# Performance work log

Hardware: AMD Instinct MI355X
Metric: run time of the kernel (lower is better)

The kernel has to match this reference:

```python
import math
import jax, jax.numpy as jnp
from jax import lax

D_MODEL = 1024
BATCH = 16
SEQ = 4096
DEPTH = 1
DEC_BATCH = 32
DEC_SEQ = 32
PAST_LEN = 1024

CHUNK = 64
QBLOCK = 128
EPS = 1e-6
NEG_INF = -1e30

A_HEADS = 8
A_HEAD_DIM = 64
A_WIDTH = A_HEADS * A_HEAD_DIM
DECAY_LORA = 64
AAA_LORA = 64
GATE_LORA = 160
A_COLS = 3 * A_WIDTH + DECAY_LORA + AAA_LORA + GATE_LORA
GN_EPS = 64e-5
SPLIT_A = (A_WIDTH, 2 * A_WIDTH, 3 * A_WIDTH, 3 * A_WIDTH + DECAY_LORA,
           3 * A_WIDTH + DECAY_LORA + AAA_LORA)

B_HEADS = 4
B_HEAD_DIM = 64
B_VDIM = 2 * B_HEAD_DIM
B_QK_WIDTH = B_HEADS * 2 * B_HEAD_DIM
B_V_WIDTH = B_HEADS * B_VDIM
B_COLS = 2 * B_QK_WIDTH + B_V_WIDTH

GATE_COLS = 2 * D_MODEL
N_IN = A_COLS + B_COLS + GATE_COLS
SPLIT_IN = (A_COLS, A_COLS + B_QK_WIDTH, A_COLS + 2 * B_QK_WIDTH, A_COLS + B_COLS)

D_FF = ((8 * D_MODEL + 3 * 256 - 1) // (3 * 256)) * 256


def _rmsnorm(x, g):
    xf = x.astype(jnp.float32)
    xf = xf * lax.rsqrt(jnp.mean(xf * xf, axis=-1, keepdims=True) + EPS)
    return (xf * g.astype(jnp.float32)).astype(x.dtype)


def _head_layernorm(y, w, b):
    mu = jnp.mean(y, axis=-1, keepdims=True)
    var = jnp.mean(jnp.square(y - mu), axis=-1, keepdims=True)
    yn = ((y - mu) * lax.rsqrt(var + GN_EPS)).reshape(y.shape[0], y.shape[1], -1)
    return yn * w.astype(jnp.float32) + b.astype(jnp.float32)


def _wkv_scan(r, decay, k, v, kk, b, s0):
    xs = tuple(jnp.moveaxis(z.astype(jnp.float32), 1, 0) for z in (r, decay, k, v, kk, b))

    def step(s, inp):
        r_t, d_t, k_t, v_t, kk_t, b_t = inp
        sa = jnp.einsum('bhvk,bhk->bhv', s, -kk_t)
        s = (s * d_t[:, :, None, :] + sa[..., None] * b_t[:, :, None, :]
             + v_t[..., None] * k_t[:, :, None, :])
        return s, jnp.einsum('bhvk,bhk->bhv', s, r_t)

    s_fin, ys = lax.scan(step, s0.astype(jnp.float32), xs)
    return jnp.moveaxis(ys, 0, 1), s_fin


def _rwkv7(c, shift_prev, s0, mu, w0, w2, a0, a2, g2, k_k, k_a, r_k, ln_w, ln_b):
    bsz, t = c.shape[0], c.shape[1]
    prev = jnp.concatenate([shift_prev.astype(c.dtype), c[:, :-1]], axis=1)
    xs = c + (prev - c) * mu
    r, k, v, wd, ad, gd = jnp.split(xs, SPLIT_A, axis=-1)
    w = -jax.nn.softplus(-(w0 + jnp.tanh(wd) @ w2)) - 0.5
    decay = jnp.exp(-jnp.exp(w.astype(jnp.float32)))
    a = jax.nn.sigmoid(a0 + ad @ a2)
    g = jax.nn.sigmoid(gd) @ g2
    hs = lambda z: z.reshape(bsz, t, A_HEADS, A_HEAD_DIM)
    kk = hs((k * k_k).astype(jnp.float32))
    kk = kk * lax.rsqrt(jnp.maximum(jnp.sum(kk * kk, axis=-1, keepdims=True), 1e-24))
    k = k * (1.0 + (a - 1.0) * k_a)
    r4, k4, v4, a4 = hs(r), hs(k), hs(v), hs(a)
    y, s_fin = _wkv_scan(r4, hs(decay), k4, v4, kk, kk * a4, s0)
    bonus = jnp.sum(r4 * k4 * r_k, axis=-1, keepdims=True) * v4
    y = _head_layernorm(y, ln_w, ln_b) + bonus.reshape(bsz, t, A_WIDTH).astype(jnp.float32)
    return (y * g.astype(jnp.float32)).astype(c.dtype), s_fin.astype(s0.dtype), c[:, -1:]


def _diff_core(q, k, v, lam, mask):
    s = jnp.einsum('bqhnd,bkhnd->bnhqk', q, k).astype(jnp.float32) * (B_HEAD_DIM ** -0.5)
    if mask is not None:
        s = jnp.where(mask, s, NEG_INF)
    p = jax.nn.softmax(s, axis=-1)
    attn = p[:, 0] - lam * p[:, 1]
    return jnp.einsum('bhqk,bkhe->bqhe', attn.astype(v.dtype), v)


def _diff_attn_chunk_causal(q, k, v, lam):
    bsz, t = q.shape[0], q.shape[1]
    nb = t // QBLOCK
    qb = jnp.moveaxis(q.reshape(bsz, nb, QBLOCK, B_HEADS, 2, B_HEAD_DIM), 1, 0)
    key_chunk = jnp.arange(t) // CHUNK

    def one_block(args):
        q_blk, blk = args
        q_chunk = (blk * QBLOCK + jnp.arange(QBLOCK)) // CHUNK
        mask = key_chunk[None, :] <= q_chunk[:, None]
        return _diff_core(q_blk, k, v, lam, mask)

    out = lax.map(one_block, (qb, jnp.arange(nb)))
    return jnp.moveaxis(out, 0, 1).reshape(bsz, t, B_HEADS, B_VDIM)


def _layer(x, shift_prev, s0, k_past, v_past, p, lam_init):
    bsz, t = x.shape[0], x.shape[1]
    h = _rmsnorm(x, p['norm_mix_pre'])
    c = h @ p['w_in']
    c_a, q, k, v, g_in = jnp.split(c, SPLIT_IN, axis=-1)
    y_a, s_new, shift_new = _rwkv7(c_a, shift_prev, s0, p['rwkv_mu'], p['rwkv_w0'], p['rwkv_w2'],
                                   p['rwkv_a0'], p['rwkv_a2'], p['rwkv_g2'], p['rwkv_k_k'],
                                   p['rwkv_k_a'], p['rwkv_r_k'], p['rwkv_ln_w'], p['rwkv_ln_b'])
    q = q.reshape(bsz, t, B_HEADS, 2, B_HEAD_DIM)
    k = k.reshape(bsz, t, B_HEADS, 2, B_HEAD_DIM)
    v = v.reshape(bsz, t, B_HEADS, B_VDIM)
    f32 = jnp.float32
    lam = (jnp.exp(jnp.sum(p['lq1'].astype(f32) * p['lk1'].astype(f32)))
           - jnp.exp(jnp.sum(p['lq2'].astype(f32) * p['lk2'].astype(f32))) + lam_init)
    if k_past is None:
        o = _diff_attn_chunk_causal(q, k, v, lam)
    else:
        k_all = jnp.concatenate([k_past.astype(k.dtype), k], axis=1)
        v_all = jnp.concatenate([v_past.astype(v.dtype), v], axis=1)
        o = _diff_core(q, k_all, v_all, lam, None)
    o = (_rmsnorm(o, p['subln']) * (1.0 - lam_init)).reshape(bsz, t, B_V_WIDTH)
    g_a, g_b = jnp.split(jax.nn.sigmoid(g_in + p['b_gate']), 2, axis=-1)
    mix = g_a * (y_a @ p['w_out_a']) + g_b * (o @ p['w_out_b'])
    x = x + _rmsnorm(mix @ p['w_o'], p['norm_mix_post'])
    u_g, u_v = jnp.split(_rmsnorm(x, p['norm_ffn_pre']) @ p['w_ffn_in'], 2, axis=-1)
    x = x + _rmsnorm((jax.nn.silu(u_g) * u_v) @ p['w_ffn_out'], p['norm_ffn_post'])
    return x, k, v, s_new, shift_new


def _nrm(k, shape, scale):
    return jax.random.normal(k, shape, jnp.float32) * scale


def setup_inputs(seed: int = 0) -> dict:
    key = jax.random.key(seed)
    ks = jax.random.split(key, 40)
    L = DEPTH
    return {
        'x_prompt': _nrm(ks[0], (BATCH, SEQ, D_MODEL), 1.0),
        'x_sample': _nrm(ks[1], (DEC_BATCH, DEC_SEQ, D_MODEL), 1.0),
        'cache_k': _nrm(ks[2], (L, DEC_BATCH, PAST_LEN, B_HEADS, 2, B_HEAD_DIM), 1.0),
        'cache_v': _nrm(ks[3], (L, DEC_BATCH, PAST_LEN, B_HEADS, B_VDIM), 1.0),
        'state_wkv': _nrm(ks[4], (L, DEC_BATCH, A_HEADS, A_HEAD_DIM, A_HEAD_DIM), 1.0),
        'state_shift': _nrm(ks[5], (L, DEC_BATCH, 1, A_COLS), 1.0),
        'norm_mix_pre': 1.0 + _nrm(ks[6], (L, D_MODEL), 0.05),
        'norm_mix_post': 1.0 + _nrm(ks[7], (L, D_MODEL), 0.05),
        'norm_ffn_pre': 1.0 + _nrm(ks[8], (L, D_MODEL), 0.05),
        'norm_ffn_post': 1.0 + _nrm(ks[9], (L, D_MODEL), 0.05),
        'w_in': _nrm(ks[10], (L, D_MODEL, N_IN), D_MODEL ** -0.5),
        'b_gate': _nrm(ks[11], (L, GATE_COLS), 0.1),
        'rwkv_mu': jax.random.uniform(ks[12], (L, A_COLS), jnp.float32, 0.0, 1.0),
        'rwkv_w0': jax.random.uniform(ks[13], (L, A_WIDTH), jnp.float32, -6.0, -1.0),
        'rwkv_w2': _nrm(ks[14], (L, DECAY_LORA, A_WIDTH), 0.5 * DECAY_LORA ** -0.5),
        'rwkv_a0': _nrm(ks[15], (L, A_WIDTH), 0.1),
        'rwkv_a2': _nrm(ks[16], (L, AAA_LORA, A_WIDTH), AAA_LORA ** -0.5),
        'rwkv_g2': _nrm(ks[17], (L, GATE_LORA, A_WIDTH), GATE_LORA ** -0.5),
        'rwkv_k_k': 0.85 + _nrm(ks[18], (L, A_WIDTH), 0.05),
        'rwkv_k_a': 1.0 + _nrm(ks[19], (L, A_WIDTH), 0.05),
        'rwkv_r_k': _nrm(ks[20], (L, A_HEADS, A_HEAD_DIM), 0.1),
        'rwkv_ln_w': 1.0 + _nrm(ks[21], (L, A_WIDTH), 0.05),
        'rwkv_ln_b': _nrm(ks[22], (L, A_WIDTH), 0.05),
        'diff_lq1': _nrm(ks[23], (L, B_HEAD_DIM), 0.1),
        'diff_lk1': _nrm(ks[24], (L, B_HEAD_DIM), 0.1),
        'diff_lq2': _nrm(ks[25], (L, B_HEAD_DIM), 0.1),
        'diff_lk2': _nrm(ks[26], (L, B_HEAD_DIM), 0.1),
        'diff_subln': 1.0 + _nrm(ks[27], (L, B_VDIM), 0.05),
        'w_out_a': _nrm(ks[28], (L, A_WIDTH, D_MODEL), A_WIDTH ** -0.5),
        'w_out_b': _nrm(ks[29], (L, B_V_WIDTH, D_MODEL), B_V_WIDTH ** -0.5),
        'w_o': _nrm(ks[30], (L, D_MODEL, D_MODEL), D_MODEL ** -0.5),
        'w_ffn_in': _nrm(ks[31], (L, D_MODEL, 2 * D_FF), D_MODEL ** -0.5),
        'w_ffn_out': _nrm(ks[32], (L, D_FF, D_MODEL), D_FF ** -0.5),
    }


def reference(x_prompt, x_sample, cache_k, cache_v, state_wkv, state_shift,
              norm_mix_pre, norm_mix_post, norm_ffn_pre, norm_ffn_post, w_in, b_gate,
              rwkv_mu, rwkv_w0, rwkv_w2, rwkv_a0, rwkv_a2, rwkv_g2, rwkv_k_k, rwkv_k_a,
              rwkv_r_k, rwkv_ln_w, rwkv_ln_b, diff_lq1, diff_lk1, diff_lq2, diff_lk2,
              diff_subln, w_out_a, w_out_b, w_o, w_ffn_in, w_ffn_out):
    yp, ys = x_prompt, x_sample
    bsz_p = x_prompt.shape[0]
    kp_l, vp_l, sp_l, hp_l = [], [], [], []
    ks_l, vs_l, ss_l, hs_l = [], [], [], []
    for l in range(DEPTH):
        lam_init = 0.8 - 0.6 * math.exp(-0.3 * l)
        p = dict(norm_mix_pre=norm_mix_pre[l], norm_mix_post=norm_mix_post[l],
                 norm_ffn_pre=norm_ffn_pre[l], norm_ffn_post=norm_ffn_post[l],
                 w_in=w_in[l], b_gate=b_gate[l], rwkv_mu=rwkv_mu[l], rwkv_w0=rwkv_w0[l],
                 rwkv_w2=rwkv_w2[l], rwkv_a0=rwkv_a0[l], rwkv_a2=rwkv_a2[l], rwkv_g2=rwkv_g2[l],
                 rwkv_k_k=rwkv_k_k[l], rwkv_k_a=rwkv_k_a[l], rwkv_r_k=rwkv_r_k[l],
                 rwkv_ln_w=rwkv_ln_w[l], rwkv_ln_b=rwkv_ln_b[l], lq1=diff_lq1[l], lk1=diff_lk1[l],
                 lq2=diff_lq2[l], lk2=diff_lk2[l], subln=diff_subln[l], w_out_a=w_out_a[l],
                 w_out_b=w_out_b[l], w_o=w_o[l], w_ffn_in=w_ffn_in[l], w_ffn_out=w_ffn_out[l])
        shift0 = jnp.zeros((bsz_p, 1, A_COLS), x_prompt.dtype)
        s0 = jnp.zeros((bsz_p, A_HEADS, A_HEAD_DIM, A_HEAD_DIM), x_prompt.dtype)
        yp, kp, vp, sp, hp = _layer(yp, shift0, s0, None, None, p, lam_init)
        ys, kn, vn, sn, hn = _layer(ys, state_shift[l], state_wkv[l], cache_k[l], cache_v[l], p, lam_init)
        kp_l.append(kp); vp_l.append(vp); sp_l.append(sp); hp_l.append(hp)
        ks_l.append(kn); vs_l.append(vn); ss_l.append(sn); hs_l.append(hn)
    return (yp, ys, jnp.stack(kp_l), jnp.stack(vp_l), jnp.stack(sp_l), jnp.stack(hp_l),
            jnp.stack(ks_l), jnp.stack(vs_l), jnp.stack(ss_l), jnp.stack(hs_l))
```

## Files before the change

### kernel.hip

```cpp
#include <hip/hip_runtime.h>
#include <hip/hip_cooperative_groups.h>
#include <cstdio>
#include <cstdint>
namespace cg = cooperative_groups;

typedef unsigned short u16;
typedef __attribute__((ext_vector_type(8))) short bf16x8;
typedef __attribute__((ext_vector_type(4))) float f32x4;

constexpr int TP = 65536, TS = 1024, T = TP + TS;
constexpr int ACOLS = 1824;
constexpr int LKS = 1088;
constexpr int LDS_BYTES = 73728;
constexpr float EPS = 1e-6f;

constexpr size_t OFF_YS = 67108864ull, OFF_KP = 68157440ull, OFF_VP = 101711872ull, OFF_WP = 135266304ull,
                 OFF_SHP = 135790592ull, OFF_KS = 135819776ull, OFF_VS = 136344064ull, OFF_WS = 136868352ull,
                 OFF_SHS = 137916928ull;

constexpr size_t al(size_t x) { return (x + 255) & ~(size_t)255; }
constexpr size_t O_WIN = 0;
constexpr size_t O_WOA = O_WIN + al(5504ull * 1024 * 2);
constexpr size_t O_WOB = O_WOA + al(1024ull * 512 * 2);
constexpr size_t O_WO = O_WOB + al(1024ull * 512 * 2);
// ... 150 lines not shown
    const int lr = tid >> 3, lc = (tid & 7) * 8;
    u16* sA = smem;
    u16* sB = smem + 2 * STG;
    const float* ap = A + (size_t)lr * 1024 + lc;
    const u16* bp = B + (size_t)lr * ldb + lc;
    float4 fa0, fa1, fa2, fa3, fa4, fa5, fa6, fa7;
    uint4 rb0, rb1, rb2, rb3;
#define GX_LOAD(ko)                                                  \
    fa0 = *(const float4*)(ap + (ko));                               \
    fa1 = *(const float4*)(ap + (ko) + 4);                           \
    fa2 = *(const float4*)(ap + 32 * 1024 + (ko));                   \
    fa3 = *(const float4*)(ap + 32 * 1024 + (ko) + 4);               \
    fa4 = *(const float4*)(ap + 64 * 1024 + (ko));                   \
    fa5 = *(const float4*)(ap + 64 * 1024 + (ko) + 4);               \
    fa6 = *(const float4*)(ap + 96 * 1024 + (ko));                   \
    fa7 = *(const float4*)(ap + 96 * 1024 + (ko) + 4);               \
    rb0 = *(const uint4*)(bp + (ko));                                \
    rb1 = *(const uint4*)(bp + (size_t)32 * ldb + (ko));             \
    rb2 = *(const uint4*)(bp + (size_t)64 * ldb + (ko));             \
    rb3 = *(const uint4*)(bp + (size_t)96 * ldb + (ko));
#define PKF(a, b) make_uint4(pk2(a.x, a.y), pk2(a.z, a.w), pk2(b.x, b.y), pk2(b.z, b.w))
#define GX_STORE(bo)                                                 \
    *(uint4*)(sA + (bo) + (lr + 0) * LDT + lc) = PKF(fa0, fa1);      \
    *(uint4*)(sA + (bo) + (lr + 32) * LDT + lc) = PKF(fa2, fa3);     \
    *(uint4*)(sA + (bo) + (lr + 64) * LDT + lc) = PKF(fa4, fa5);     \
    *(uint4*)(sA + (bo) + (lr + 96) * LDT + lc) = PKF(fa6, fa7);     \
    *(uint4*)(sB + (bo) + (lr + 0) * LDT + lc) = rb0;                \
    *(uint4*)(sB + (bo) + (lr + 32) * LDT + lc) = rb1;               \
    *(uint4*)(sB + (bo) + (lr + 64) * LDT + lc) = rb2;               \
    *(uint4*)(sB + (bo) + (lr + 96) * LDT + lc) = rb3;
    GX_LOAD(0)
    GX_STORE(0)
    __syncthreads();
    for (int kt = 0; kt < nkt; ++kt) {
        const int buf = kt & 1;
        if (kt + 1 < nkt) { GX_LOAD((kt + 1) * 64) }
        __builtin_amdgcn_sched_barrier(0);
        const u16* cA = sA + buf * STG + (wm * 64 + l16) * LDT + g * 8;
        const u16* cB = sB + buf * STG + (wn * 64 + l16) * LDT + g * 8;
#pragma unroll
        for (int ks = 0; ks < 2; ++ks) {
            bf16x8 xf[4], wf[4];
#pragma unroll
            for (int i = 0; i < 4; ++i) {
                xf[i] = *(const bf16x8*)(cA + i * 16 * LDT + ks * 32);
                wf[i] = *(const bf16x8*)(cB + i * 16 * LDT + ks * 32);
            }
#pragma unroll
            for (int nt = 0; nt < 4; ++nt)
#pragma unroll
                for (int mt = 0; mt < 4; ++mt) acc[nt][mt] = MFMA(wf[nt], xf[mt], acc[nt][mt]);
        }
        __builtin_amdgcn_sched_barrier(0);
        if (kt + 1 < nkt) { GX_STORE((buf ^ 1) * STG) }
        __syncthreads();
    }
}
__device__ __forceinline__ void zero_acc(f32x4 (&acc)[4][4]) {
#pragma unroll
    for (int i = 0; i < 4; ++i)
#pragma unroll
        for (int j = 0; j < 4; ++j) acc[i][j] = (f32x4){0.f, 0.f, 0.f, 0.f};
}
__device__ __forceinline__ void tile_map(int t, int NT, int& mt, int& nt) {
    const int x = t & 7, u = t >> 3;
    const int gsz = 8 * NT;
    const int g = u / gsz;
    const int w = u - g * gsz;
    const int rows = (g < 8) ? 8 : 1;
    const int q = w / rows;
    mt = x * 65 + g * 8 + (w - q * rows);
    nt = q;
}

__device__ __forceinline__ void tr_tile(const float* __restrict__ in, int R, int C, int ldin, u16* __restrict__ out, int ldout,
                        const float* __restrict__ scale, int r0, int c0, int Cout, bool perm, float* tile) {
    const int tid = threadIdx.x;
    {
        const int tx = tid & 63, ty = tid >> 6;
        const int c = c0 + tx;
        for (int rr = ty; rr < 64; rr += 4) {
            const int r = r0 + rr;
            float v = 0.f;
            if (r < R && c < C) {
                v = in[(size_t)r * ldin + c];
                if (scale) v *= scale[r];
            }
            tile[rr * 65 + tx] = v;
        }
    }
    __syncthreads();
    {
        const int rch = (tid & 7) * 8;
#pragma unroll
        for (int pass = 0; pass < 2; ++pass) {
            const int cc = (tid >> 3) + pass * 32;
            const int c = c0 + cc;
            if (c < Cout && r0 + rch < R) {
                float v[8];
#pragma unroll
                for (int k = 0; k < 8; ++k) v[k] = tile[(rch + k) * 65 + cc];
                int orow = c;
                if (perm) {
                    const int type = c >= 2816 ? 1 : 0;
                    const int j = c - type * 2816;
                    orow = (j >> 4) * 32 + type * 16 + (j & 15);
                }
                uint4 o = make_uint4(pk2(v[0], v[1]), pk2(v[2], v[3]), pk2(v[4], v[5]), pk2(v[6], v[7]));
                *(uint4*)(out + (size_t)orow * ldout + r0 + rch) = o;
            }
        }
    }
    __syncthreads();
}

__device__ __forceinline__ void phase0(const Params& p, unsigned char* smem) {
    float* tile = (float*)smem;
    const int tid = threadIdx.x, lane = tid & 63, wid = tid >> 6;
    unsigned char* ws = p.ws;
    const int G = gridDim.x;
    for (int u = blockIdx.x; u < 8136; u += G) {
        const float* in;
        int R, C, Cout, ldout, tl;
        u16* out;
        const float* scale = nullptr;
        bool perm = false;
        if (u < 1376) { tl = u; in = p.w_in; R = 1024; C = 5408; Cout = 5504; out = (u16*)(ws + O_WIN); ldout = 1024; scale = p.n_mix_pre; }
        else if (u < 1504) { tl = u - 1376; in = p.w_out_a; R = 512; C = 1024; Cout = 1024; out = (u16*)(ws + O_WOA); ldout = 512; }
        else if (u < 1632) { tl = u - 1504; in = p.w_out_b; R = 512; C = 1024; Cout = 1024; out = (u16*)(ws + O_WOB); ldout = 512; }
        else if (u < 1888) { tl = u - 1632; in = p.w_o; R = 1024; C = 1024; Cout = 1024; out = (u16*)(ws + O_WO); ldout = 1024; }
        else if (u < 3296) { tl = u - 1888; in = p.w_ffn_in; R = 1024; C = 5632; Cout = 5632; out = (u16*)(ws + O_WFI); ldout = 1024; scale = p.n_ffn_pre; perm = true; }
        else if (u < 4000) { tl = u - 3296; in = p.w_ffn_out; R = 2816; C = 1024; Cout = 1024; out = (u16*)(ws + O_WFO); ldout = 2816; }
        else if (u < 4008) { tl = u - 4000; in = p.w2; R = 64; C = 512; Cout = 512; out = (u16*)(ws + O_W2); ldout = 64; }
        else if (u < 4016) { tl = u - 4008; in = p.a2; R = 64; C = 512; Cout = 512; out = (u16*)(ws + O_A2); ldout = 64; }
        else if (u < 4040) { tl = u - 4016; in = p.g2; R = 160; C = 512; Cout = 512; out = (u16*)(ws + O_G2); ldout = 160; }
        else {
            tl = u - 4040;
            const int b = tl >> 7;
            tl &= 127;
            in = p.cache_v + (size_t)b * 1024 * 512; R = 1024; C = 512; Cout = 512;
            out = (u16*)(ws + O_VTS) + (size_t)b * 512 * LKS; ldout = LKS;
        }
        const int ctiles = (Cout + 63) >> 6;
        const int rt = tl / ctiles, ct = tl - rt * ctiles;
        tr_tile(in, R, C, C, out, ldout, scale, rt * 64, ct * 64, Cout, perm, tile);
    }
    {
        u16* xb = (u16*)(ws + O_XB);
        float* rs1 = (float*)(ws + O_RS1);
        for (int m = blockIdx.x * 4 + wid; m < T; m += G * 4) {
            const float* xr = (m < TP) ? p.x_prompt + (size_t)m * 1024 : p.x_sample + (size_t)(m - TP) * 1024;
            float ss = 0.f;
#pragma unroll
            for (int i = 0; i < 4; ++i) {
                const float4 v = *(const float4*)(xr + i * 256 + lane * 4);
                ss += v.x * v.x + v.y * v.y + v.z * v.z + v.w * v.w;
                *(uint2*)(xb + (size_t)m * 1024 + i * 256 + lane * 4) = pk4(v.x, v.y, v.z, v.w);
            }
            ss = wave_sum(ss);
            if (lane == 0) rs1[m] = rsqrtf(ss * (1.f / 1024.f) + EPS);
        }
    }
    {
        u16* kS = (u16*)(ws + O_KS);
        const int n8 = 32 * 1024 * 64;
        for (int i = blockIdx.x * 256 + tid; i < n8; i += G * 256) {
            const int b = i >> 16, rem = i & 65535, key = rem >> 6, c8 = rem & 63;
            const float4 v0 = *(const float4*)(p.cache_k + (size_t)i * 8);
            const float4 v1 = *(const float4*)(p.cache_k + (size_t)i * 8 + 4);
            *(uint4*)(kS + ((size_t)b * LKS + key) * 512 + c8 * 8) =
                make_uint4(pk2(v0.x, v0.y), pk2(v0.z, v0.w), pk2(v1.x, v1.y), pk2(v1.z, v1.w));
        }
        for (int i = blockIdx.x * 256 + tid; i < 32 * 32 * 64; i += G * 256) {
            const int b = i >> 11, rem = i & 2047, row = rem >> 6, c8 = rem & 63;
            *(uint4*)(kS + ((size_t)b * LKS + 1056 + row) * 512 + c8 * 8) = make_uint4(0, 0, 0, 0);
        }
        u16* vtS = (u16*)(ws + O_VTS);
        for (int i = blockIdx.x * 256 + tid; i < 32 * 512 * 4; i += G * 256) {
            const int row = i >> 2, c8 = i & 3;
            *(uint4*)(vtS + (size_t)row * LKS + 1056 + c8 * 8) = make_uint4(0, 0, 0, 0);
        }
    }
    {
        u16* cA = (u16*)(ws + O_CA);
        for (int i = blockIdx.x * 256 + tid; i < 48 * ACOLS; i += G * 256) {
            const int s = i / ACOLS, c = i - s * ACOLS;
            float v = 0.f;
            size_t row;
            if (s < 16) row = (size_t)s * 4097;
            else { row = (size_t)16 * 4097 + (size_t)(s - 16) * 33; v = p.state_shift[(size_t)(s - 16) * ACOLS + c]; }
            cA[row * ACOLS + c] = f2bf(v);
        }
        if (blockIdx.x == 0 && tid == 0) {
            float d1 = 0.f, d2 = 0.f;
            for (int i = 0; i < 64; ++i) { d1 += p.lq1[i] * p.lk1[i]; d2 += p.lq2[i] * p.lk2[i]; }
            float* sc = (float*)(ws + O_SCAL);
            sc[0] = __expf(d1) - __expf(d2) + 0.2f;
            for (int i = 1; i < 32; ++i) ((unsigned*)sc)[i] = 0u;
        }
    }
}

__device__ __forceinline__ void phase1(const Params& p, unsigned char* smem) {
    unsigned char* ws = p.ws;
    const u16* xb = (const u16*)(ws + O_XB);
    const u16* W = (const u16*)(ws + O_WIN);
    const float* rs1 = (const float*)(ws + O_RS1);
    u16* cA = (u16*)(ws + O_CA);
    u16* qb = (u16*)(ws + O_QB);
    u16* kP = (u16*)(ws + O_KP);
    u16* kS = (u16*)(ws + O_KS);
    u16* vtP = (u16*)(ws + O_VTP);
    u16* vtS = (u16*)(ws + O_VTS);
    float* out = p.out;
    const int tid = threadIdx.x, lane = tid & 63, wid = tid >> 6, wm = wid >> 1, wn = wid & 1, l16 = lane & 15, g = lane >> 4;
    constexpr int NT = 43;
    u16* gate = (u16*)p.out;
    for (int t = blockIdx.x; t < 520 * NT; t += gridDim.x) {
        int mtile, ntile;
        tile_map(t, NT, mtile, ntile);
        const int m0 = mtile * 128, n0 = ntile * 128;
        f32x4 acc[4][4];
        zero_acc(acc);
        gemm_loop(xb + (size_t)m0 * 1024, 1024, W + (size_t)n0 * 1024, 1024, 16, (u16*)smem, acc);
#pragma unroll
        for (int mt = 0; mt < 4; ++mt) {
            const int m = m0 + wm * 64 + mt * 16 + l16;
            const float rs = rs1[m];
            const bool isP = m < TP;
            int seq, tt;
            if (isP) { seq = m >> 12; tt = m & 4095; }
            else { const int ms = m - TP; seq = 16 + (ms >> 5); tt = ms & 31; }
            const size_t carow = (size_t)m + seq + 1;
            const bool last = isP ? (tt == 4095) : (tt == 31);
#pragma unroll
            for (int nt = 0; nt < 4; ++nt) {
                const int n = n0 + wn * 64 + nt * 16 + g * 4;
                if (n >= 5408) continue;
                f32x4 v = acc[nt][mt];
                v[0] *= rs; v[1] *= rs; v[2] *= rs; v[3] *= rs;
                if (n < 1824) {
                    *(uint2*)(cA + carow * ACOLS + n) = pk4(v[0], v[1], v[2], v[3]);
                    if (last) {
                        float* so = isP ? out + OFF_SHP + (size_t)seq * ACOLS + n : out + OFF_SHS + (size_t)(seq - 16) * ACOLS + n;
                        *(float4*)so = make_float4(v[0], v[1], v[2], v[3]);
                    }
                } else if (n < 2336) {
                    *(uint2*)(qb + (size_t)m * 512 + (n - 1824)) = pk4(v[0], v[1], v[2], v[3]);
                } else if (n < 2848) {
                    const int c = n - 2336;
                    if (isP) {
                        *(uint2*)(kP + (size_t)m * 512 + c) = pk4(v[0], v[1], v[2], v[3]);
                        *(float4*)(out + OFF_KP + (size_t)m * 512 + c) = make_float4(v[0], v[1], v[2], v[3]);
                    } else {
                        *(uint2*)(kS + ((size_t)(seq - 16) * LKS + 1024 + tt) * 512 + c) = pk4(v[0], v[1], v[2], v[3]);
                        *(float4*)(out + OFF_KS + (size_t)(m - TP) * 512 + c) = make_float4(v[0], v[1], v[2], v[3]);
                    }
                } else if (n < 3360) {
                    const int c = n - 2848;
                    if (isP) {
                        *(float4*)(out + OFF_VP + (size_t)m * 512 + c) = make_float4(v[0], v[1], v[2], v[3]);
                        u16* d = vtP + ((size_t)seq * 512 + c) * 4096 + tt;
                        d[0] = f2bf(v[0]); d[4096] = f2bf(v[1]); d[2 * 4096] = f2bf(v[2]); d[3 * 4096] = f2bf(v[3]);
                    } else {
                        *(float4*)(out + OFF_VS + (size_t)(m - TP) * 512 + c) = make_float4(v[0], v[1], v[2], v[3]);
                        u16* d = vtS + ((size_t)(seq - 16) * 512 + c) * LKS + 1024 + tt;
                        d[0] = f2bf(v[0]); d[LKS] = f2bf(v[1]); d[2 * LKS] = f2bf(v[2]); d[3 * LKS] = f2bf(v[3]);
                    }
                } else {
                    const int c = n - 3360;
                    const float4 bg = *(const float4*)(p.b_gate + c);
                    *(uint2*)(gate + (size_t)m * 2048 + c) =
                        pk4(sigmoidf_(v[0] + bg.x), sigmoidf_(v[1] + bg.y), sigmoidf_(v[2] + bg.z), sigmoidf_(v[3] + bg.w));
                }
            }
        }
    }
}

__device__ __forceinline__ void lerp8(const u16* cur, const u16* prv, const float* mu, int col, float (&xs)[8]) {
    const uint4 cu = *(const uint4*)(cur + col);
    const uint4 pv = *(const uint4*)(prv + col);
    const float4 m0 = *(const float4*)(mu + col);
    const float4 m1 = *(const float4*)(mu + col + 4);
    const unsigned cw[4] = {cu.x, cu.y, cu.z, cu.w}, pw[4] = {pv.x, pv.y, pv.z, pv.w};
    const float mm[8] = {m0.x, m0.y, m0.z, m0.w, m1.x, m1.y, m1.z, m1.w};
#pragma unroll
    for (int i = 0; i < 4; ++i) {
        const float c0 = bflo(cw[i]), c1 = bfhi(cw[i]), p0 = bflo(pw[i]), p1 = bfhi(pw[i]);
        xs[2 * i] = c0 + (p0 - c0) * mm[2 * i];
        xs[2 * i + 1] = c1 + (p1 - c1) * mm[2 * i + 1];
    }
}
__device__ __forceinline__ void lerp4(const u16* cur, const u16* prv, const float* mu, int col, float (&xs)[4]) {
    const uint2 cu = *(const uint2*)(cur + col);
    const uint2 pv = *(const uint2*)(prv + col);
    const float4 m0 = *(const float4*)(mu + col);
    float c0 = bflo(cu.x), c1 = bfhi(cu.x), c2 = bflo(cu.y), c3 = bfhi(cu.y);
    xs[0] = c0 + (bflo(pv.x) - c0) * m0.x;
    xs[1] = c1 + (bfhi(pv.x) - c1) * m0.y;
    xs[2] = c2 + (bflo(pv.y) - c2) * m0.z;
    xs[3] = c3 + (bfhi(pv.y) - c3) * m0.w;
}
__device__ __forceinline__ bf16x8 packfrag(const float (&v)[8]) {
    return as_frag(make_uint4(pk2(v[0], v[1]), pk2(v[2], v[3]), pk2(v[4], v[5]), pk2(v[6], v[7])));
}

__device__ __forceinline__ void phase2(const Params& p, unsigned char* smem) {
    unsigned char* ws = p.ws;
    const u16* cA = (const u16*)(ws + O_CA);
    const u16* w2t = (const u16*)(ws + O_W2);
    const u16* a2t = (const u16*)(ws + O_A2);
    const u16* g2t = (const u16*)(ws + O_G2);
    u16* SI = (u16*)(ws + O_SI);
    u16* Gb = (u16*)(ws + O_G);
    float4* rk4 = (float4*)(ws + O_RK);
    const int tid = threadIdx.x, lane = tid & 63, wid = tid >> 6, l16 = lane & 15, g = lane >> 4;
    float* sp = (float*)smem;
    for (int i = tid; i < 1824; i += 256) sp[i] = p.mu[i];
    for (int i = tid; i < 512; i += 256) {
        sp[1824 + i] = p.w0[i]; sp[2336 + i] = p.a0[i]; sp[2848 + i] = p.k_k[i]; sp[3360 + i] = p.k_a[i]; sp[3872 + i] = p.r_k[i];
    }
    __syncthreads();
    for (int u = blockIdx.x; u < T / 64; u += gridDim.x) {
        const int mw = u * 64 + wid * 16;
        const int m = mw + l16;
        const bool isP = mw < TP;
        int seq, tt;
        if (isP) { seq = m >> 12; tt = m & 4095; }
        else { const int ms = m - TP; seq = 16 + (ms >> 5); tt = ms & 31; }
        const u16* cur = cA + ((size_t)m + seq + 1) * ACOLS;
        const u16* prv = cur - ACOLS;
        bf16x8 xw[2], xa[2], xg[5];
#pragma unroll
        for (int s = 0; s < 9; ++s) {
            float xs[8];
            lerp8(cur, prv, sp, 1536 + s * 32 + g * 8, xs);
            if (s < 2) {
#pragma unroll
                for (int i = 0; i < 8; ++i) xs[i] = 1.f - 2.f / (__expf(2.f * xs[i]) + 1.f);
                xw[s] = packfrag(xs);
            } else if (s < 4) {
                xa[s - 2] = packfrag(xs);
            } else {
#pragma unroll
                for (int i = 0; i < 8; ++i) xs[i] = sigmoidf_(xs[i]);
                xg[s - 4] = packfrag(xs);
            }
        }
        for (int h = 0; h < 8; ++h) {
            float kkr[16], av[16];
            float ssq = 0.f, rkacc = 0.f, bracc = 0.f, kracc = 0.f;
            const size_t sirow = isP ? ((size_t)(seq * 8 + h) * 4096 + tt) : ((size_t)128 * 4096 + (size_t)((seq - 16) * 8 + h) * 32 + tt);
            u16* sib = SI + sirow * 384;
#pragma unroll
            for (int nt = 0; nt < 4; ++nt) {
                const int wrow = h * 64 + nt * 16 + l16;
                f32x4 accw = {0.f, 0.f, 0.f, 0.f}, acca = accw, accg = accw;
#pragma unroll
                for (int s = 0; s < 2; ++s) {
                    accw = MFMA(*(const bf16x8*)(w2t + wrow * 64 + s * 32 + g * 8), xw[s], accw);
                    acca = MFMA(*(const bf16x8*)(a2t + wrow * 64 + s * 32 + g * 8), xa[s], acca);
                }
#pragma unroll
                for (int s = 0; s < 5; ++s) accg = MFMA(*(const bf16x8*)(g2t + wrow * 160 + s * 32 + g * 8), xg[s], accg);
                const int ch = h * 64 + nt * 16 + g * 4;
                float xr[4], xk[4], xv[4];
                lerp4(cur, prv, sp, ch, xr);
                lerp4(cur, prv, sp, 512 + ch, xk);
                lerp4(cur, prv, sp, 1024 + ch, xv);
                const float4 w0 = *(const float4*)(sp + 1824 + ch), a0 = *(const float4*)(sp + 2336 + ch), kk4 = *(const float4*)(sp + 2848 + ch),
                             ka4 = *(const float4*)(sp + 3360 + ch), rk4 = *(const float4*)(sp + 3872 + ch);
                const float w0a[4] = {w0.x, w0.y, w0.z, w0.w}, a0a[4] = {a0.x, a0.y, a0.z, a0.w}, kka[4] = {kk4.x, kk4.y, kk4.z, kk4.w},
                            kaa[4] = {ka4.x, ka4.y, ka4.z, ka4.w}, rka[4] = {rk4.x, rk4.y, rk4.z, rk4.w};
                float ev[4], kp[4], dr[4];
#pragma unroll
                for (int r = 0; r < 4; ++r) {
                    const float z = -(w0a[r] + accw[r]);
                    const float sp = (z > 20.f) ? z : __logf(1.f + __expf(z));
                    ev[r] = __expf(-sp - 0.5f);
                    const float a = sigmoidf_(a0a[r] + acca[r]);
                    const float kraw = xk[r] * kka[r];
                    ssq += kraw * kraw;
                    kp[r] = xk[r] * (1.f + (a - 1.f) * kaa[r]);
                    rkacc += xr[r] * kp[r] * rka[r];
                    kracc += xr[r] * kp[r];
                    bracc += kraw * a * xr[r];
                    dr[r] = xr[r] * __expf(-ev[r]);
                    kkr[nt * 4 + r] = kraw;
                    av[nt * 4 + r] = a;
                }
                const int co = nt * 16 + g * 4;
                *(uint2*)(sib + 0 * 64 + co) = pk4(dr[0], dr[1], dr[2], dr[3]);
                *(uint2*)(sib + 1 * 64 + co) = pk4(ev[0], ev[1], ev[2], ev[3]);
                *(uint2*)(sib + 2 * 64 + co) = pk4(kp[0], kp[1], kp[2], kp[3]);
                *(uint2*)(sib + 3 * 64 + co) = pk4(xv[0], xv[1], xv[2], xv[3]);
                *(uint2*)(Gb + (size_t)m * 512 + ch) = pk4(accg[0], accg[1], accg[2], accg[3]);
            }
            ssq = red_g(ssq);
            rkacc = red_g(rkacc);
            bracc = red_g(bracc);
            kracc = red_g(kracc);
            const float inv = rsqrtf(fmaxf(ssq, 1e-24f));
#pragma unroll
            for (int nt = 0; nt < 4; ++nt) {
                const int co = nt * 16 + g * 4;
                float k0 = kkr[nt * 4 + 0] * inv, k1 = kkr[nt * 4 + 1] * inv, k2 = kkr[nt * 4 + 2] * inv, k3 = kkr[nt * 4 + 3] * inv;
                *(uint2*)(sib + 4 * 64 + co) = pk4(k0, k1, k2, k3);
                *(uint2*)(sib + 5 * 64 + co) = pk4(k0 * av[nt * 4 + 0], k1 * av[nt * 4 + 1], k2 * av[nt * 4 + 2], k3 * av[nt * 4 + 3]);
            }
            if (g == 0) rk4[(size_t)m * 8 + h] = make_float4(rkacc, bracc * inv, kracc, 0.f);
        }
    }
}

typedef float v2f __attribute__((ext_vector_type(2)));
__device__ __forceinline__ void scan_item(const Params& p, const u16* __restrict__ si, int nch, const float* __restrict__ s0, float* __restrict__ sout,
                          int m0, int h, int half, unsigned char* smem) {
    float* inb = (float*)smem;
    float* ybuf = (float*)(smem + 49152);
    float* scal = (float*)(smem + 53248);
    unsigned char* ws = p.ws;
    const float4* rk4 = (const float4*)(ws + O_RK);
    u16* yraw = (u16*)(ws + O_YRAW);
    const int tid = threadIdx.x;
    const int vp = tid >> 3, kq = tid & 7;
    const int row = half * 32 + vp;
    v2f S[4];
    if (s0) {
        const float4 a = *(const float4*)(s0 + row * 64 + kq * 8), b = *(const float4*)(s0 + row * 64 + kq * 8 + 4);
        S[0] = (v2f){a.x, a.y}; S[1] = (v2f){a.z, a.w}; S[2] = (v2f){b.x, b.y}; S[3] = (v2f){b.z, b.w};
    } else {
#pragma unroll
        for (int j = 0; j < 4; ++j) S[j] = (v2f){0.f, 0.f};
    }
    uint4 st0, st1, st2;
    float4 sq = make_float4(0.f, 0.f, 0.f, 0.f);
    st0 = *(const uint4*)(si + (0 * 256 + tid) * 8);
    st1 = *(const uint4*)(si + (1 * 256 + tid) * 8);
    st2 = *(const uint4*)(si + (2 * 256 + tid) * 8);
    if (tid < 16) sq = rk4[(m0 + tid) * 8 + h];
#define S_WRITE1(sv, i, buf)                                                                                          \
    {                                                                                                                 \
        const int idx = (i) * 256 + tid;                                                                              \
        const int vec = (idx % 48) >> 3;                                                                              \
        float v[8] = {bflo(sv.x), bfhi(sv.x), bflo(sv.y), bfhi(sv.y), bflo(sv.z), bfhi(sv.z), bflo(sv.w), bfhi(sv.w)}; \
        if (vec == 1) {                                                                                               \
            _Pragma("unroll") for (int k = 0; k < 8; ++k) v[k] = __expf(-v[k]);                                       \
        }                                                                                                             \
        float* d = inb + (buf) * 6144 + idx * 8;                                                                      \
        *(float4*)d = make_float4(v[0], v[1], v[2], v[3]);                                                            \
        *(float4*)(d + 4) = make_float4(v[4], v[5], v[6], v[7]);                                                      \
    }
#define stage_write(buf) S_WRITE1(st0, 0, buf) S_WRITE1(st1, 1, buf) S_WRITE1(st2, 2, buf) if (tid < 16) *(float4*)(scal + (buf) * 64 + tid * 4) = sq;
    stage_write(0)
    __syncthreads();
    for (int c = 0; c < nch; ++c) {
        const int buf = c & 1;
        if (c + 1 < nch) {
            const u16* sn = si + (c + 1) * 6144 + tid * 8;
            st0 = *(const uint4*)(sn);
            st1 = *(const uint4*)(sn + 2048);
            st2 = *(const uint4*)(sn + 4096);
            if (tid < 16) sq = rk4[(m0 + (c + 1) * 16 + tid) * 8 + h];
        }
        const float* cb = inb + buf * 6144;
        const float* cs = scal + buf * 64;
#pragma unroll 2
        for (int tt = 0; tt < 16; ++tt) {
            const float* base = cb + tt * 384;
            v2f kk[4], dr[4], dd[4], bb[4], kv[4];
#define LD8(dst, off)                                                      \
    {                                                                      \
        const float4 q0 = *(const float4*)(base + (off) + kq * 8);         \
        const float4 q1 = *(const float4*)(base + (off) + kq * 8 + 4);     \
        dst[0] = (v2f){q0.x, q0.y}; dst[1] = (v2f){q0.z, q0.w};            \
        dst[2] = (v2f){q1.x, q1.y}; dst[3] = (v2f){q1.z, q1.w};            \
    }
            LD8(kk, 256) LD8(dr, 0) LD8(dd, 64) LD8(bb, 320) LD8(kv, 128)
            const float vv = base[192 + row];
            const float2 brkr = *(const float2*)(cs + tt * 4 + 1);
            v2f a0 = S[0] * kk[0], a1 = S[1] * kk[1], q0 = S[0] * dr[0], q1 = S[1] * dr[1];
            a0 = __builtin_elementwise_fma(S[2], kk[2], a0);
            a1 = __builtin_elementwise_fma(S[3], kk[3], a1);
            q0 = __builtin_elementwise_fma(S[2], dr[2], q0);
            q1 = __builtin_elementwise_fma(S[3], dr[3], q1);
            a0 += a1;
            q0 += q1;
            const float sa = -red8(a0.x + a0.y);
            const float pp = red8(q0.x + q0.y);
            const float y = pp + sa * brkr.x + vv * brkr.y;
            if (kq == 0) ybuf[tt * 32 + vp] = y;
            const v2f sav = (v2f){sa, sa}, vvv = (v2f){vv, vv};
#pragma unroll
            for (int j = 0; j < 4; ++j) S[j] = __builtin_elementwise_fma(S[j], dd[j], __builtin_elementwise_fma(vvv, kv[j], sav * bb[j]));
        }
        __syncthreads();
        {
            const int tt = tid >> 4, e2 = (tid & 15) * 2;
            const float2 y2 = *(const float2*)(ybuf + tt * 32 + e2);
            *(unsigned*)(yraw + (m0 + c * 16 + tt) * 512 + h * 64 + half * 32 + e2) = pk2(y2.x, y2.y);
        }
        if (c + 1 < nch) { stage_write(buf ^ 1) }
        __syncthreads();
    }
    {
        float* d0 = sout + row * 64 + kq * 8;
        *(float4*)d0 = make_float4(S[0].x, S[0].y, S[1].x, S[1].y);
        *(float4*)(d0 + 4) = make_float4(S[2].x, S[2].y, S[3].x, S[3].y);
    }
}

__device__ __forceinline__ void ln_pass(const Params& p) {
    unsigned char* ws = p.ws;
    const u16* yraw = (const u16*)(ws + O_YRAW);
    const u16* Gb = (const u16*)(ws + O_G);
    const u16* SI = (const u16*)(ws + O_SI);
    const float4* rk4 = (const float4*)(ws + O_RK);
    u16* ya = (u16*)(ws + O_YA);
    const int tid = threadIdx.x, cq = (tid & 15) * 4;
    for (int q0 = blockIdx.x * 16; q0 < T * 8; q0 += gridDim.x * 16) {
        const int q = q0 + (tid >> 4);
        const int m = q >> 3, h = q & 7;
        const int e = m * 512 + h * 64 + cq;
        const uint2 yv = *(const uint2*)(yraw + e);
        const float y0 = bflo(yv.x), y1 = bfhi(yv.x), y2 = bflo(yv.y), y3 = bfhi(yv.y);
        const float mean = red16(y0 + y1 + y2 + y3) * (1.f / 64.f);
        const float d0 = y0 - mean, d1 = y1 - mean, d2 = y2 - mean, d3 = y3 - mean;
        const float var = red16(d0 * d0 + d1 * d1 + d2 * d2 + d3 * d3) * (1.f / 64.f);
        const float rstd = rsqrtf(var + 64e-5f);
        const float rkv = rk4[q].x;
        int sirow;
        if (m < TP) sirow = ((m >> 12) * 8 + h) * 4096 + (m & 4095);
        else { const int ms = m - TP; sirow = 128 * 4096 + ((ms >> 5) * 8 + h) * 32 + (ms & 31); }
        const uint2 vq = *(const uint2*)(SI + (size_t)sirow * 384 + 192 + cq);
        const uint2 gg = *(const uint2*)(Gb + e);
        const float4 lw = *(const float4*)(p.ln_w + h * 64 + cq), lb = *(const float4*)(p.ln_b + h * 64 + cq);
        const float o0 = (d0 * rstd * lw.x + lb.x + rkv * bflo(vq.x)) * bflo(gg.x);
        const float o1 = (d1 * rstd * lw.y + lb.y + rkv * bfhi(vq.x)) * bfhi(gg.x);
        const float o2 = (d2 * rstd * lw.z + lb.z + rkv * bflo(vq.y)) * bflo(gg.y);
        const float o3 = (d3 * rstd * lw.w + lb.w + rkv * bfhi(vq.y)) * bfhi(gg.y);
        *(uint2*)(ya + e) = pk4(o0, o1, o2, o3);
    }
}

constexpr int KLD = 136, VLD = 72;
__device__ __forceinline__ void attn_item(const u16* __restrict__ Q, int nq, const u16* __restrict__ K, const u16* __restrict__ Vt, int ldv, int nkt,
                          int lastvalid, u16* __restrict__ O, float lam, const float* __restrict__ subln, unsigned char* smem) {
    u16* sK = (u16*)smem;
    u16* sV = (u16*)(smem + 2 * 64 * KLD * 2);
    float* ex = (float*)smem;
    const int tid = threadIdx.x, lane = tid & 63, wid = tid >> 6, l16 = lane & 15, g = lane >> 4;
    const int n = wid >> 1, qh = wid & 1;
    const bool active = (qh * 32) < nq;
    bf16x8 qf[2][2];
#pragma unroll
    for (int qt = 0; qt < 2; ++qt)
#pragma unroll
        for (int s = 0; s < 2; ++s) {
            const int row = qh * 32 + qt * 16 + l16;
            uint4 v = make_uint4(0, 0, 0, 0);
            if (row < nq) v = *(const uint4*)(Q + (row * 512 + n * 64 + s * 32 + g * 8));
            qf[qt][s] = as_frag(v);
        }
    f32x4 o[2][8];
#pragma unroll
    for (int qt = 0; qt < 2; ++qt)
#pragma unroll
        for (int et = 0; et < 8; ++et) o[qt][et] = (f32x4){0.f, 0.f, 0.f, 0.f};
    float mrow[2] = {-1e30f, -1e30f}, lrow[2] = {0.f, 0.f};
    uint4 kr0, kr1, kr2, kr3, vr0, vr1, vr2, vr3;
    const int krow = tid >> 4, kch = (tid & 15) * 8;
    const int vrow = tid >> 3, vch = (tid & 7) * 8;
    const int ko_ = krow * 512 + kch;
    const int vo_ = vrow * ldv + vch;
#define A_LOAD(key0)                                                      \
    kr0 = *(const uint4*)(K + (ko_ + ((key0) + 0) * 512));                \
    kr1 = *(const uint4*)(K + (ko_ + ((key0) + 16) * 512));               \
    kr2 = *(const uint4*)(K + (ko_ + ((key0) + 32) * 512));               \
    kr3 = *(const uint4*)(K + (ko_ + ((key0) + 48) * 512));               \
    vr0 = *(const uint4*)(Vt + (vo_ + (key0)));                           \
    vr1 = *(const uint4*)(Vt + (vo_ + 32 * ldv + (key0)));                \
    vr2 = *(const uint4*)(Vt + (vo_ + 64 * ldv + (key0)));                \
    vr3 = *(const uint4*)(Vt + (vo_ + 96 * ldv + (key0)));
#define A_STORE(nb)                                                       \
    *(uint4*)(sK + (nb) * 64 * KLD + (krow + 0) * KLD + kch) = kr0;       \
    *(uint4*)(sK + (nb) * 64 * KLD + (krow + 16) * KLD + kch) = kr1;      \
    *(uint4*)(sK + (nb) * 64 * KLD + (krow + 32) * KLD + kch) = kr2;      \
    *(uint4*)(sK + (nb) * 64 * KLD + (krow + 48) * KLD + kch) = kr3;      \
    *(uint4*)(sV + (nb) * 128 * VLD + (vrow + 0) * VLD + vch) = vr0;      \
    *(uint4*)(sV + (nb) * 128 * VLD + (vrow + 32) * VLD + vch) = vr1;     \
    *(uint4*)(sV + (nb) * 128 * VLD + (vrow + 64) * VLD + vch) = vr2;     \
    *(uint4*)(sV + (nb) * 128 * VLD + (vrow + 96) * VLD + vch) = vr3;
    A_LOAD(0)
    A_STORE(0)
    __syncthreads();
    constexpr float SC = 0.125f * 1.4426950408889634f;
    for (int kt = 0; kt < nkt; ++kt) {
        const int buf = kt & 1;
        if (kt + 1 < nkt) { A_LOAD((kt + 1) * 64) }
        __builtin_amdgcn_sched_barrier(0);
        if (active) {
            const int valid = (kt == nkt - 1) ? lastvalid : 64;
            const u16* cK = sK + buf * 64 * KLD + l16 * KLD + n * 64 + g * 8;
            const u16* cV = sV + buf * 128 * VLD + l16 * VLD + g * 4;
            f32x4 s[4][2];
#pragma unroll
            for (int k16 = 0; k16 < 4; ++k16) {
                const bf16x8 kf0 = *(const bf16x8*)(cK + k16 * 16 * KLD);
                const bf16x8 kf1 = *(const bf16x8*)(cK + k16 * 16 * KLD + 32);
#pragma unroll
                for (int qt = 0; qt < 2; ++qt) {
                    f32x4 z = {0.f, 0.f, 0.f, 0.f};
                    z = MFMA(kf0, qf[qt][0], z);
                    s[k16][qt] = MFMA(kf1, qf[qt][1], z);
                }
            }
            bf16x8 pf[2][2];
#pragma unroll
            for (int qt = 0; qt < 2; ++qt) {
                float mx = -1e30f;
#pragma unroll
                for (int k16 = 0; k16 < 4; ++k16)
#pragma unroll
                    for (int r = 0; r < 4; ++r) {
                        float v = s[k16][qt][r] * SC;
                        if (k16 * 16 >= valid) v = -1e30f;
                        s[k16][qt][r] = v;
                        mx = fmaxf(mx, v);
                    }
                mx = fmaxf(mx, __shfl_xor(mx, 16));
                mx = fmaxf(mx, __shfl_xor(mx, 32));
                const float mnew = fmaxf(mrow[qt], mx);
                const float alpha = exp2f(mrow[qt] - mnew);
                mrow[qt] = mnew;
                float psum = 0.f;
#pragma unroll
                for (int k16 = 0; k16 < 4; ++k16)
#pragma unroll
                    for (int r = 0; r < 4; ++r) {
                        const float pv = exp2f(s[k16][qt][r] - mnew);
                        s[k16][qt][r] = pv;
                        psum += pv;
                    }
                lrow[qt] = lrow[qt] * alpha + psum;
#pragma unroll
                for (int et = 0; et < 8; ++et) {
                    o[qt][et][0] *= alpha; o[qt][et][1] *= alpha; o[qt][et][2] *= alpha; o[qt][et][3] *= alpha;
                }
#pragma unroll
                for (int kb = 0; kb < 2; ++kb)
                    pf[qt][kb] = as_frag(make_uint4(pk2(s[2 * kb][qt][0], s[2 * kb][qt][1]), pk2(s[2 * kb][qt][2], s[2 * kb][qt][3]),
                                                    pk2(s[2 * kb + 1][qt][0], s[2 * kb + 1][qt][1]), pk2(s[2 * kb + 1][qt][2], s[2 * kb + 1][qt][3])));
            }
#pragma unroll
            for (int et = 0; et < 8; ++et)
#pragma unroll
                for (int kb = 0; kb < 2; ++kb) {
                    const uint2 lo = *(const uint2*)(cV + et * 16 * VLD + kb * 32);
                    const uint2 hi = *(const uint2*)(cV + et * 16 * VLD + kb * 32 + 16);
                    const bf16x8 vf = as_frag(make_uint4(lo.x, lo.y, hi.x, hi.y));
#pragma unroll
                    for (int qt = 0; qt < 2; ++qt) o[qt][et] = MFMA(vf, pf[qt][kb], o[qt][et]);
                }
        }
        __builtin_amdgcn_sched_barrier(0);
        if (kt + 1 < nkt) { A_STORE(buf ^ 1) }
        __syncthreads();
    }
    float inv[2];
#pragma unroll
    for (int qt = 0; qt < 2; ++qt) {
        const float l = red_g(lrow[qt]);
        inv[qt] = 1.f / fmaxf(l, 1e-30f);
    }
    if (active && n == 1) {
#pragma unroll
        for (int qt = 0; qt < 2; ++qt)
#pragma unroll
            for (int et = 0; et < 8; ++et) {
                const f32x4 v = o[qt][et];
                *(float4*)(ex + (qh * 32 + qt * 16 + l16) * 132 + et * 16 + g * 4) =
                    make_float4(v[0] * inv[qt], v[1] * inv[qt], v[2] * inv[qt], v[3] * inv[qt]);
            }
    }
    __syncthreads();
    if (active && n == 0) {
#pragma unroll
        for (int qt = 0; qt < 2; ++qt) {
            const int row = qh * 32 + qt * 16 + l16;
            float ss = 0.f;
#pragma unroll
            for (int et = 0; et < 8; ++et) {
                const float4 o2 = *(const float4*)(ex + row * 132 + et * 16 + g * 4);
                f32x4 v = o[qt][et];
                v[0] = v[0] * inv[qt] - lam * o2.x;
                v[1] = v[1] * inv[qt] - lam * o2.y;
                v[2] = v[2] * inv[qt] - lam * o2.z;
                v[3] = v[3] * inv[qt] - lam * o2.w;
// ... 319 lines not shown
```

Before: 7.091 ms.

## Prefetch phase2 LoRA weights and lerp inputs; split tail units by head

```diff
diff --git a/kernel.hip b/kernel.hip
--- a/kernel.hip
+++ b/kernel.hip
@@ -476,6 +476,14 @@
     xs[2] = c2 + (bflo(pv.y) - c2) * m0.z;
     xs[3] = c3 + (bfhi(pv.y) - c3) * m0.w;
 }
+__device__ __forceinline__ void lerp4w(const uint2 cu, const uint2 pv, const float* mu, int col, float (&xs)[4]) {
+    const float4 m0 = *(const float4*)(mu + col);
+    const float c0 = bflo(cu.x), c1 = bfhi(cu.x), c2 = bflo(cu.y), c3 = bfhi(cu.y);
+    xs[0] = c0 + (bflo(pv.x) - c0) * m0.x;
+    xs[1] = c1 + (bfhi(pv.x) - c1) * m0.y;
+    xs[2] = c2 + (bflo(pv.y) - c2) * m0.z;
+    xs[3] = c3 + (bfhi(pv.y) - c3) * m0.w;
+}
 __device__ __forceinline__ bf16x8 packfrag(const float (&v)[8]) {
     return as_frag(make_uint4(pk2(v[0], v[1]), pk2(v[2], v[3]), pk2(v[4], v[5]), pk2(v[6], v[7])));
 }
@@ -496,7 +504,12 @@
         sp[1824 + i] = p.w0[i]; sp[2336 + i] = p.a0[i]; sp[2848 + i] = p.k_k[i]; sp[3360 + i] = p.k_a[i]; sp[3872 + i] = p.r_k[i];
     }
     __syncthreads();
-    for (int u = blockIdx.x; u < T / 64; u += gridDim.x) {
+    const int NU = (T / 64) / (int)gridDim.x * (int)gridDim.x;
+    const int NW = NU + (T / 64 - NU) * 8;
+    for (int uu = blockIdx.x; uu < NW; uu += gridDim.x) {
+        int u, h_lo, h_hi;
+        if (uu < NU) { u = uu; h_lo = 0; h_hi = 8; }
+        else { const int v = uu - NU; u = NU + (v >> 3); h_lo = v & 7; h_hi = h_lo + 1; }
         const int mw = u * 64 + wid * 16;
         const int m = mw + l16;
         const bool isP = mw < TP;
@@ -522,27 +535,43 @@
                 xg[s - 4] = packfrag(xs);
             }
         }
-        for (int h = 0; h < 8; ++h) {
+        bf16x8 nw0, nw1, na0, na1;
+        uint2 ncr, npr, nck, npk, ncv, npv;
+#define P2_FETCH(hh, ntt)                                                          \
+        {                                                                          \
+            const int wr_ = (hh) * 64 + (ntt) * 16 + l16;                          \
+            nw0 = *(const bf16x8*)(w2t + wr_ * 64 + g * 8);                        \
+            nw1 = *(const bf16x8*)(w2t + wr_ * 64 + 32 + g * 8);                   \
+            na0 = *(const bf16x8*)(a2t + wr_ * 64 + g * 8);                        \
+            na1 = *(const bf16x8*)(a2t + wr_ * 64 + 32 + g * 8);                   \
+            const int ch_ = (hh) * 64 + (ntt) * 16 + g * 4;                        \
+            ncr = *(const uint2*)(cur + ch_);        npr = *(const uint2*)(prv + ch_);        \
+            nck = *(const uint2*)(cur + 512 + ch_);  npk = *(const uint2*)(prv + 512 + ch_);  \
+            ncv = *(const uint2*)(cur + 1024 + ch_); npv = *(const uint2*)(prv + 1024 + ch_); \
+        }
+        P2_FETCH(h_lo, 0)
+        for (int h = h_lo; h < h_hi; ++h) {
             float kkr[16], av[16];
             float ssq = 0.f, rkacc = 0.f, bracc = 0.f, kracc = 0.f;
             const size_t sirow = isP ? ((size_t)(seq * 8 + h) * 4096 + tt) : ((size_t)128 * 4096 + (size_t)((seq - 16) * 8 + h) * 32 + tt);
             u16* sib = SI + sirow * 384;
 #pragma unroll
             for (int nt = 0; nt < 4; ++nt) {
-                const int wrow = h * 64 + nt * 16 + l16;
-                f32x4 accw = {0.f, 0.f, 0.f, 0.f}, acca = accw, accg = accw;
-#pragma unroll
-                for (int s = 0; s < 2; ++s) {
-                    accw = MFMA(*(const bf16x8*)(w2t + wrow * 64 + s * 32 + g * 8), xw[s], accw);
-                    acca = MFMA(*(const bf16x8*)(a2t + wrow * 64 + s * 32 + g * 8), xa[s], acca);
-                }
-#pragma unroll
-                for (int s = 0; s < 5; ++s) accg = MFMA(*(const bf16x8*)(g2t + wrow * 160 + s * 32 + g * 8), xg[s], accg);
+                const bf16x8 cw0 = nw0, cw1 = nw1, ca0 = na0, ca1 = na1;
+                const uint2 ccr = ncr, cpr = npr, cck = nck, cpk = npk, ccv = ncv, cpv = npv;
+                if (nt < 3) { P2_FETCH(h, nt + 1) } else if (h + 1 < h_hi) { P2_FETCH(h + 1, 0) }
+                const u16* gw_ = g2t + (h * 64 + nt * 16 + l16) * 160 + g * 8;
+                const bf16x8 cg0 = *(const bf16x8*)(gw_), cg1 = *(const bf16x8*)(gw_ + 32), cg2 = *(const bf16x8*)(gw_ + 64),
+                             cg3 = *(const bf16x8*)(gw_ + 96), cg4 = *(const bf16x8*)(gw_ + 128);
+                __builtin_amdgcn_sched_barrier(0);
+                f32x4 accw = {0.f, 0.f, 0.f, 0.f}, acca = accw;
+                accw = MFMA(cw0, xw[0], accw); accw = MFMA(cw1, xw[1], accw);
+                acca = MFMA(ca0, xa[0], acca); acca = MFMA(ca1, xa[1], acca);
                 const int ch = h * 64 + nt * 16 + g * 4;
                 float xr[4], xk[4], xv[4];
-                lerp4(cur, prv, sp, ch, xr);
-                lerp4(cur, prv, sp, 512 + ch, xk);
-                lerp4(cur, prv, sp, 1024 + ch, xv);
+                lerp4w(ccr, cpr, sp, ch, xr);
+                lerp4w(cck, cpk, sp, 512 + ch, xk);
+                lerp4w(ccv, cpv, sp, 1024 + ch, xv);
                 const float4 w0 = *(const float4*)(sp + 1824 + ch), a0 = *(const float4*)(sp + 2336 + ch), kk4 = *(const float4*)(sp + 2848 + ch),
                              ka4 = *(const float4*)(sp + 3360 + ch), rk4 = *(const float4*)(sp + 3872 + ch);
                 const float w0a[4] = {w0.x, w0.y, w0.z, w0.w}, a0a[4] = {a0.x, a0.y, a0.z, a0.w}, kka[4] = {kk4.x, kk4.y, kk4.z, kk4.w},
@@ -569,6 +598,9 @@
                 *(uint2*)(sib + 1 * 64 + co) = pk4(ev[0], ev[1], ev[2], ev[3]);
                 *(uint2*)(sib + 2 * 64 + co) = pk4(kp[0], kp[1], kp[2], kp[3]);
                 *(uint2*)(sib + 3 * 64 + co) = pk4(xv[0], xv[1], xv[2], xv[3]);
+                f32x4 accg = {0.f, 0.f, 0.f, 0.f};
+                accg = MFMA(cg0, xg[0], accg); accg = MFMA(cg1, xg[1], accg); accg = MFMA(cg2, xg[2], accg);
+                accg = MFMA(cg3, xg[3], accg); accg = MFMA(cg4, xg[4], accg);
                 *(uint2*)(Gb + (size_t)m * 512 + ch) = pk4(accg[0], accg[1], accg[2], accg[3]);
             }
             ssq = red_g(ssq);
```

Result: no change. 7.022 ms (-1.0%).
